# Kernel tuning notes

Hardware: AMD Instinct MI355X
Metric: run time of the kernel (lower is better)

The kernel has to match this reference:

```python
"""Hybrid decoder block (post-norm, DeepNorm): two parallel causal token mixers
(HGRN2 gated linear recurrence with state expansion, MoBA block-sparse attention)
read the same post-normalised residual stream through one combined input projection,
are projected to D_MODEL per branch, merged by per-channel sigmoid gates and passed
through one output projection; then a SwiGLU FFN. Each sub-layer uses
x <- LayerNorm(alpha * x + sublayer(x)).

Inputs: x (BATCH, SEQ, D_MODEL) float32 plus per-layer weights (leading DEPTH axis)
and the HGRN2 lower-bound logits (DEPTH + 1, D_MODEL) shared by all layers.
Output: (BATCH, SEQ, D_MODEL).
"""
import jax
import jax.numpy as jnp
from jax import lax
import numpy as np

D_MODEL = 1024
BATCH = 4
SEQ = 4096
DEPTH = 1

HGRN_HEADS = 8
HGRN_DK = D_MODEL // HGRN_HEADS
HGRN_DV = D_MODEL // HGRN_HEADS
HGRN_CHUNK = 64
MOBA_HEADS = 8
MOBA_HD = D_MODEL // MOBA_HEADS
MOBA_BLOCK = 256
MOBA_TOPK = 3
MOBA_QCHUNK = 16
ROPE_THETA = 10000.0
D_FF = ((8 * D_MODEL + 3 * 256 - 1) // (3 * 256)) * 256
N_PROJ = 2 * HGRN_HEADS * HGRN_DK + 2 * HGRN_HEADS * HGRN_DV + 3 * MOBA_HEADS * MOBA_HD + 2 * D_MODEL
DN_ALPHA = (2.0 * DEPTH) ** 0.25
DN_BETA = (8.0 * DEPTH) ** -0.25
LN_EPS = 1e-5
RMS_EPS = 1e-6


def layer_norm(x, w, b):
    xf = x.astype(jnp.float32)
    mu = jnp.mean(xf, axis=-1, keepdims=True)
    var = jnp.mean(jnp.square(xf - mu), axis=-1, keepdims=True)
    y = (xf - mu) * lax.rsqrt(var + LN_EPS) * w.astype(jnp.float32) + b.astype(jnp.float32)
    return y.astype(x.dtype)


def rms_norm(x, w):
    xf = x.astype(jnp.float32)
    y = xf * lax.rsqrt(jnp.mean(jnp.square(xf), axis=-1, keepdims=True) + RMS_EPS)
    return y * w.astype(jnp.float32)


def apply_rope(t):
    S, hd = t.shape[1], t.shape[-1]
    half = hd // 2
    inv_freq = ROPE_THETA ** (-jnp.arange(half, dtype=jnp.float32) / half)
    ang = jnp.arange(S, dtype=jnp.float32)[:, None] * inv_freq[None, :]
    cos = jnp.cos(ang)[None, :, None, :]
    sin = jnp.sin(ang)[None, :, None, :]
    tf = t.astype(jnp.float32)
    t1, t2 = tf[..., :half], tf[..., half:]
    return jnp.concatenate([t1 * cos - t2 * sin, t2 * cos + t1 * sin], axis=-1).astype(t.dtype)


def hgrn2_mixer(q, f_logit, inp, lb):
    B, S, H, dk = q.shape
    dv = inp.shape[-1]
    C = HGRN_CHUNK
    nc = S // C
    lb = lb.reshape(H, dk)
    z = f_logit.astype(jnp.float32)
    log_f = jnp.logaddexp(jnp.log(lb), jnp.log1p(-lb) + jax.nn.log_sigmoid(z))
    k = (1.0 - lb) * jax.nn.sigmoid(-z)
    qf = jax.nn.silu(q.astype(jnp.float32))
    v = inp.astype(jnp.float32)

    def to_chunks(t):
        return t.reshape(B, nc, C, H, t.shape[-1]).transpose(1, 0, 3, 2, 4)

    causal = jnp.tril(jnp.ones((C, C), dtype=bool))[:, :, None]

    def step(state, xs):
        qc, kc, vc, lfc = xs
        G = jnp.cumsum(lfc, axis=2)
        diff = G[:, :, :, None, :] - G[:, :, None, :, :]
        decay = jnp.exp(jnp.where(causal, diff, -jnp.inf))
        scores = jnp.einsum('bhtsd,bhtd,bhsd->bhts', decay, qc, kc)
        o = jnp.einsum('bhts,bhsv->bhtv', scores, vc) + jnp.einsum('bhtd,bhdv->bhtv', qc * jnp.exp(G), state)
        g_last = G[:, :, -1, :]
        new_state = jnp.exp(g_last)[..., None] * state + jnp.einsum(
            'bhsd,bhsv->bhdv', kc * jnp.exp(g_last[:, :, None, :] - G), vc)
        return new_state, o

    s0 = jnp.zeros((B, H, dk, dv), jnp.float32)
    _, o = lax.scan(step, s0, (to_chunks(qf), to_chunks(k), to_chunks(v), to_chunks(log_f)))
    return o.transpose(1, 0, 3, 2, 4).reshape(B, S, H, dv)


def moba_attention(q, k, v):
    B, S, H, hd = q.shape
    BLK = MOBA_BLOCK
    QC = MOBA_QCHUNK
    nb = -(-S // BLK)
    Sp = nb * BLK
    nq = S // QC
    topk = min(MOBA_TOPK, nb)
    scale = hd ** -0.5
    qh = q.transpose(0, 2, 1, 3)
    pad = ((0, 0), (0, 0), (0, Sp - S), (0, 0))
    kb = jnp.pad(k.transpose(0, 2, 1, 3), pad).reshape(B, H, nb, BLK, hd)
    vb = jnp.pad(v.transpose(0, 2, 1, 3), pad).reshape(B, H, nb, BLK, hd)
    k_mean = jnp.mean(kb.astype(jnp.float32), axis=3)
    gate = jnp.einsum('bhsd,bhnd->bhsn', qh.astype(jnp.float32), k_mean)
    own = jnp.arange(S) // BLK
    past = jnp.arange(nb)[None, :] < own[:, None]
    gate = jnp.where(past, gate, -jnp.inf)
    _, sel = lax.top_k(gate, topk)

    q_ch = qh.reshape(B, H, nq, QC, hd).transpose(2, 0, 1, 3, 4)
    sel_ch = sel.reshape(B, H, nq, QC, topk).transpose(2, 0, 1, 3, 4)
    gather = jax.vmap(jax.vmap(lambda blocks, ix: blocks[ix]))

    def attend(args):
        ci, qc, sc = args
        start = ci * QC
        qpos = start + jnp.arange(QC)
        ob = start // BLK
        kpos = ob * BLK + jnp.arange(BLK)
        k_own = lax.dynamic_index_in_dim(kb, ob, axis=2, keepdims=False)
        v_own = lax.dynamic_index_in_dim(vb, ob, axis=2, keepdims=False)
        k_sel = gather(kb, sc)
        v_sel = gather(vb, sc)
        s_sel = jnp.einsum('bhqd,bhqnkd->bhqnk', qc, k_sel).astype(jnp.float32) * scale
        valid = sc < (qpos // BLK)[:, None]
        s_sel = jnp.where(valid[..., None], s_sel, -jnp.inf).reshape(B, H, QC, topk * BLK)
        s_own = jnp.einsum('bhqd,bhkd->bhqk', qc, k_own).astype(jnp.float32) * scale
        s_own = jnp.where(kpos[None, :] <= qpos[:, None], s_own, -jnp.inf)
        p = jax.nn.softmax(jnp.concatenate([s_sel, s_own], axis=-1), axis=-1).astype(qc.dtype)
        p_sel = p[..., :topk * BLK].reshape(B, H, QC, topk, BLK)
        p_own = p[..., topk * BLK:]
        return (jnp.einsum('bhqnk,bhqnkd->bhqd', p_sel, v_sel)
                + jnp.einsum('bhqk,bhkd->bhqd', p_own, v_own))

    o = lax.map(attend, (jnp.arange(nq), q_ch, sel_ch))
    return o.transpose(1, 0, 3, 2, 4).reshape(B, S, H, hd)


def hybrid_layer(x, w_in, lb, hgrn_norm_w, w_branch_a, w_branch_b, b_gate, w_out,
                 ln1_w, ln1_b, w_ffn_in, w_ffn_down, ln2_w, ln2_b):
    B, S, D = x.shape
    proj = jnp.einsum('bsd,dn->bsn', x, w_in)
    sizes = (HGRN_HEADS * HGRN_DK, HGRN_HEADS * HGRN_DK, HGRN_HEADS * HGRN_DV, HGRN_HEADS * HGRN_DV,
             MOBA_HEADS * MOBA_HD, MOBA_HEADS * MOBA_HD, MOBA_HEADS * MOBA_HD, 2 * D_MODEL)
    offsets = np.cumsum(sizes)[:-1].tolist()
    hq, hf, hi, hg, mq, mk, mv, gate_logits = jnp.split(proj, offsets, axis=-1)

    o_a = hgrn2_mixer(hq.reshape(B, S, HGRN_HEADS, HGRN_DK), hf.reshape(B, S, HGRN_HEADS, HGRN_DK),
                      hi.reshape(B, S, HGRN_HEADS, HGRN_DV), lb)
    y_a = rms_norm(o_a, hgrn_norm_w.reshape(HGRN_HEADS, HGRN_DV)) * jax.nn.silu(
        hg.reshape(B, S, HGRN_HEADS, HGRN_DV).astype(jnp.float32))
    y_a = y_a.reshape(B, S, HGRN_HEADS * HGRN_DV).astype(x.dtype)

    q_b = apply_rope(mq.reshape(B, S, MOBA_HEADS, MOBA_HD))
    k_b = apply_rope(mk.reshape(B, S, MOBA_HEADS, MOBA_HD))
    y_b = moba_attention(q_b, k_b, mv.reshape(B, S, MOBA_HEADS, MOBA_HD)).reshape(B, S, MOBA_HEADS * MOBA_HD)

    z_a = jnp.einsum('bsc,cd->bsd', y_a, w_branch_a)
    z_b = jnp.einsum('bsc,cd->bsd', y_b, w_branch_b)
    g_a, g_b = jnp.split(jax.nn.sigmoid(gate_logits + b_gate), 2, axis=-1)
    mixed = jnp.einsum('bsc,cd->bsd', g_a * z_a + g_b * z_b, w_out)
    x = layer_norm(DN_ALPHA * x + mixed, ln1_w, ln1_b)

    h = jnp.einsum('bsd,df->bsf', x, w_ffn_in)
    h_gate, h_up = jnp.split(h, 2, axis=-1)
    y = jnp.einsum('bsf,fd->bsd', jax.nn.silu(h_gate) * h_up, w_ffn_down)
    return layer_norm(DN_ALPHA * x + y, ln2_w, ln2_b)


def setup_inputs(seed: int = 0) -> dict:
    key = jax.random.key(seed)
    ks = jax.random.split(key, 16)

    def nrm(k, shape, scale):
        return jax.random.normal(k, shape, jnp.float32) * scale

    d_a = HGRN_HEADS * HGRN_DV
    d_b = MOBA_HEADS * MOBA_HD
    return {
        'x': nrm(ks[0], (BATCH, SEQ, D_MODEL), 1.0),
        'w_in': nrm(ks[1], (DEPTH, D_MODEL, N_PROJ), D_MODEL ** -0.5),
        'lb_logits': nrm(ks[2], (DEPTH + 1, HGRN_HEADS * HGRN_DK), 0.1),
        'hgrn_norm_w': 1.0 + nrm(ks[3], (DEPTH, d_a), 0.02),
        'w_branch_a': nrm(ks[4], (DEPTH, d_a, D_MODEL), d_a ** -0.5),
        'w_branch_b': nrm(ks[5], (DEPTH, d_b, D_MODEL), d_b ** -0.5),
        'b_gate': nrm(ks[6], (DEPTH, 2 * D_MODEL), 0.1),
        'w_out': nrm(ks[7], (DEPTH, D_MODEL, D_MODEL), D_MODEL ** -0.5 * DN_BETA),
        'ln1_w': 1.0 + nrm(ks[8], (DEPTH, D_MODEL), 0.02),
        'ln1_b': nrm(ks[9], (DEPTH, D_MODEL), 0.02),
        'w_ffn_in': nrm(ks[10], (DEPTH, D_MODEL, 2 * D_FF), D_MODEL ** -0.5),
        'w_ffn_down': nrm(ks[11], (DEPTH, D_FF, D_MODEL), D_FF ** -0.5 * DN_BETA),
        'ln2_w': 1.0 + nrm(ks[12], (DEPTH, D_MODEL), 0.02),
        'ln2_b': nrm(ks[13], (DEPTH, D_MODEL), 0.02),
    }


def reference(x, w_in, lb_logits, hgrn_norm_w, w_branch_a, w_branch_b, b_gate, w_out,
              ln1_w, ln1_b, w_ffn_in, w_ffn_down, ln2_w, ln2_b):
    lower_bounds = jnp.cumsum(jax.nn.softmax(lb_logits.astype(jnp.float32), axis=0), axis=0)
    h = x
    for l in range(DEPTH):
        h = hybrid_layer(h, w_in[l], lower_bounds[l], hgrn_norm_w[l], w_branch_a[l], w_branch_b[l],
                         b_gate[l], w_out[l], ln1_w[l], ln1_b[l], w_ffn_in[l], w_ffn_down[l],
                         ln2_w[l], ln2_b[l])
    return h
```

## Files before the change

kernel.hip:

```cpp
#include <hip/hip_runtime.h>
#include <hip/hip_cooperative_groups.h>
#include <cstdio>
namespace cg = cooperative_groups;

#define LAS __attribute__((address_space(3)))
typedef unsigned short bf16_t;
typedef short bf16x8 __attribute__((ext_vector_type(8)));
typedef short s16x4 __attribute__((ext_vector_type(4)));
typedef float f32x4 __attribute__((ext_vector_type(4)));
typedef unsigned u32x4 __attribute__((ext_vector_type(4)));
typedef unsigned u32x2 __attribute__((ext_vector_type(2)));
typedef _Float16 h16x8 __attribute__((ext_vector_type(8)));

#ifndef N_LAUNCH_MODE
#define N_LAUNCH_MODE 1
#endif

constexpr int T_ = 16384, D_ = 1024, S_ = 4096, DFF = 2816;
constexpr float DN_ALPHA = 1.189207115002721f;
constexpr size_t MB = 1u << 20;
constexpr size_t O_XB = 0, O_MM = 0, O_WIN = 32 * MB, O_WBR = 50 * MB, O_WOUT = 54 * MB, O_WFI = 56 * MB, O_WFD = 67 * MB,
                 O_COS = 73 * MB, O_SIN = 74 * MB, O_KM = 75 * MB, O_LB = 75 * MB + 256 * 1024, O_GT = 75 * MB + 512 * 1024, O_SEG = 76 * MB,
                 O_QF = 92 * MB, O_LF = 124 * MB, O_VH = 156 * MB, O_SG = 188 * MB, O_YA = 220 * MB,
                 O_MQ = 92 * MB, O_MK = 124 * MB, O_MV = 156 * MB, O_YB = 188 * MB, O_R1 = 92 * MB, O_X1B = 220 * MB, O_ACT = 76 * MB, O_R2 = 164 * MB;
// ... 151 lines not shown
                    for (int m = 0; m < 4; ++m) {
                        const size_t off = (size_t)(row0 + ai * 128 + m * 16) * 1024 + cs;
                        f32x4 v0 = acc[ai][bj][m][0], v1 = acc[ai][bj][m][1];
                        if (seg == 1) {
                            h16x8 hv;
#pragma unroll
                            for (int j = 0; j < 4; ++j) { hv[j] = (_Float16)__logf(l0[j] + (1.0f - l0[j]) * sigmoidf_(v0[j])); hv[4 + j] = (_Float16)__logf(l1[j] + (1.0f - l1[j]) * sigmoidf_(v1[j])); }
                            *(h16x8*)(LF + off) = hv;
                        } else {
                            if (seg == 0 || seg == 3) {
#pragma unroll
                                for (int j = 0; j < 4; ++j) { v0[j] = siluf_(v0[j]); v1[j] = siluf_(v1[j]); } }
                            const u32x4 pk = pack8(v0, v1);
                            if (seg == 0) *(u32x4*)(QF + off) = pk; else if (seg == 2) *(u32x4*)(VH + off) = pk; else *(u32x4*)(SG + off) = pk;
                        }
                        __builtin_amdgcn_sched_barrier(0);
                    }
            }
        } else {
            const int c = (u.pn - 16) * 128 + wc * 32 + 8 * fq;
            const f32x4 ba0 = *(const f32x4*)(bg + c), ba1 = *(const f32x4*)(bg + c + 4), bb0 = *(const f32x4*)(bg + 1024 + c), bb1 = *(const f32x4*)(bg + 1024 + c + 4);
#pragma unroll
            for (int ai = 0; ai < 2; ++ai)
#pragma unroll
                for (int m = 0; m < 4; ++m) {
                    const size_t off = (size_t)(row0 + ai * 128 + m * 16) * 1024 + c;
                    f32x4 a0, a1, r0, r1;
#pragma unroll
                    for (int j = 0; j < 4; ++j) {
                        a0[j] = sigmoidf_(acc[ai][0][m][0][j] + ba0[j]); a1[j] = sigmoidf_(acc[ai][0][m][1][j] + ba1[j]);
                        r0[j] = sigmoidf_(acc[ai][1][m][0][j] + bb0[j]) / a0[j]; r1[j] = sigmoidf_(acc[ai][1][m][1][j] + bb1[j]) / a1[j]; }
                    *(u32x4*)(GA + off) = pack8(a0, a1); *(u32x4*)(GR + off) = pack8(r0, r1); __builtin_amdgcn_sched_barrier(0);
                }
        }
    }
};
struct EpiProjB {
    static constexpr bool HAS_MID = false;
    bf16_t* MQ; bf16_t* MK; bf16_t* MV; float* KM; const float* COS; const float* SIN;
    __device__ __forceinline__ void mid(Acc&, const Unit&, int, int, int, int) const {}
    __device__ __forceinline__ void operator()(const Acc& acc, const Unit& u, int wr, int wc, int fr, int fq) const {
        const int row0 = u.pm * 256 + wr * 64 + fr, seg = u.pn >> 2;
        if (seg == 2) {
            const int cs0 = (u.pn & 3) * 256 + wc * 32 + 8 * fq;
#pragma unroll
            for (int bj = 0; bj < 2; ++bj)
#pragma unroll
                for (int ai = 0; ai < 2; ++ai)
#pragma unroll
                    for (int m = 0; m < 4; ++m)
                        *(u32x4*)(MV + (size_t)(row0 + ai * 128 + m * 16) * 1024 + cs0 + bj * 128) = pack8(acc[ai][bj][m][0], acc[ai][bj][m][1]);
        } else {
            const int head = 2 * (u.pn & 3) + (wc >> 1), i0 = 32 * (wc & 1) + 8 * fq;
            const float sc = seg == 0 ? 0.08838834764831845f * 1.4426950408889634f : 1.0f;
            f32x4 s1a = {0.f, 0.f, 0.f, 0.f}, s1b = s1a, s2a = s1a, s2b = s1a;
#pragma unroll
            for (int ai = 0; ai < 2; ++ai)
#pragma unroll
                for (int m = 0; m < 4; ++m) {
                    const int row = row0 + ai * 128 + m * 16, pos = row & (S_ - 1);
                    const f32x4 c0 = *(const f32x4*)(COS + pos * 64 + i0), c1 = *(const f32x4*)(COS + pos * 64 + i0 + 4);
                    const f32x4 n0 = *(const f32x4*)(SIN + pos * 64 + i0), n1 = *(const f32x4*)(SIN + pos * 64 + i0 + 4);
                    const f32x4 x1a = acc[ai][0][m][0], x1b = acc[ai][0][m][1], x2a = acc[ai][1][m][0], x2b = acc[ai][1][m][1];
                    f32x4 o1a = (x1a * c0 - x2a * n0) * sc, o1b = (x1b * c1 - x2b * n1) * sc, o2a = (x2a * c0 + x1a * n0) * sc, o2b = (x2b * c1 + x1b * n1) * sc;
                    const size_t off = (size_t)row * 1024 + head * 128 + i0;
                    if (seg == 0) { *(u32x4*)(MQ + off) = pack8(o1a, o1b); *(u32x4*)(MQ + off + 64) = pack8(o2a, o2b); }
                    else { *(u32x4*)(MK + off) = pack8(o1a, o1b); *(u32x4*)(MK + off + 64) = pack8(o2a, o2b); }
                    s1a += o1a; s1b += o1b; s2a += o2a; s2b += o2b;
                    asm volatile("" : "+v"(s1a), "+v"(s1b), "+v"(s2a), "+v"(s2b));
                    __builtin_amdgcn_sched_barrier(0);
                }
            if (seg == 1) {
#pragma unroll
                for (int sh = 1; sh < 16; sh <<= 1)
#pragma unroll
                    for (int j = 0; j < 4; ++j) { s1a[j] += __shfl_xor(s1a[j], sh); s1b[j] += __shfl_xor(s1b[j], sh); s2a[j] += __shfl_xor(s2a[j], sh); s2b[j] += __shfl_xor(s2b[j], sh); }
                if (fr == 0) {
                    float* km = KM + ((size_t)((u.pm >> 4) * 8 + head) * 16 + (u.pm & 15)) * 128 + i0;
#pragma unroll
                    for (int j = 0; j < 4; ++j) { atomicAdd(km + j, s1a[j] * (1.0f / 256.0f)); atomicAdd(km + 4 + j, s1b[j] * (1.0f / 256.0f)); atomicAdd(km + 64 + j, s2a[j] * (1.0f / 256.0f)); atomicAdd(km + 68 + j, s2b[j] * (1.0f / 256.0f)); }
                }
            }
        }
    }
};
struct EpiBranch {
    static constexpr bool HAS_MID = true;
    const bf16_t* GA; const bf16_t* GR; bf16_t* MM;
    __device__ __forceinline__ void mid(Acc& acc, const Unit& u, int wr, int wc, int fr, int fq) const {
        int row0 = u.pm * 256 + wr * 64 + fr; const int c0 = u.pn * 256 + wc * 32 + 8 * fq;
        asm volatile("" : "+v"(row0));
#pragma unroll
        for (int ai = 0; ai < 2; ++ai)
#pragma unroll
            for (int m = 0; m < 4; ++m)
#pragma unroll
                for (int bj = 0; bj < 2; ++bj) {
                    const u32x4 w = *(const u32x4*)(GR + (size_t)(row0 + ai * 128 + m * 16) * 1024 + c0 + bj * 128);
                    acc[ai][bj][m][0] *= (f32x4){bflo(w.x), bfhi(w.x), bflo(w.y), bfhi(w.y)}; acc[ai][bj][m][1] *= (f32x4){bflo(w.z), bfhi(w.z), bflo(w.w), bfhi(w.w)}; __builtin_amdgcn_sched_barrier(0);
                }
    }
    __device__ __forceinline__ void operator()(const Acc& acc, const Unit& u, int wr, int wc, int fr, int fq) const {
        const int row0 = u.pm * 256 + wr * 64 + fr, c0 = u.pn * 256 + wc * 32 + 8 * fq;
#pragma unroll
        for (int ai = 0; ai < 2; ++ai)
#pragma unroll
            for (int m = 0; m < 4; ++m)
// ... 210 lines not shown
#pragma unroll
            for (int r = 0; r < 4; ++r) eg[r] = EG[16 * wid + 4 * g + r];
#pragma unroll
            for (int vt = 0; vt < 8; ++vt) {
                f32x4 L = st[vt];
#pragma unroll
                for (int kk = 0; kk < 2; ++kk) { const bf16x8 vb = *(const LAS bf16x8*)(lds + HVT + (16 * vt + fr) * 144 + (32 * kk + 8 * g) * 2); L = mfma16(ka[kk], vb, L); }
#pragma unroll
                for (int r = 0; r < 4; ++r) st[vt][r] = eg[r] * L[r];
            }
        }
        if (FULL) {
            __syncthreads();
            const int ttl = wid & 3, tq = 16 * ttl + fr;
            float ss = 0.f;
#pragma unroll
            for (int i = 0; i < 4; ++i) {
                const int vt = 4 * (wid >> 2) + i; f32x4 o = oacc[i];
#pragma unroll
                for (int kk = 0; kk < 2; ++kk) {
                    const bf16x8 va = *(const LAS bf16x8*)(lds + HVT + (16 * vt + fr) * 144 + (32 * kk + 8 * g) * 2);
                    const bf16x8 pb = *(const LAS bf16x8*)(lds + HP + tq * 144 + (32 * kk + 8 * g) * 2);
                    o = mfma16(va, pb, o);
                }
                oacc[i] = o; ss += o[0] * o[0] + o[1] * o[1] + o[2] * o[2] + o[3] * o[3];
            }
            ss += __shfl_xor(ss, 16); ss += __shfl_xor(ss, 32);
            if (g == 0) RS[(wid >> 2) * 64 + tq] = ss;
            __syncthreads();
            const float rn = rsqrtf((RS[tq] + RS[64 + tq]) * (1.0f / 128.0f) + 1e-6f);
            const float* nw = a.in[3] + col0;
#pragma unroll
            for (int i = 0; i < 4; ++i) {
                const int v0 = 16 * (4 * (wid >> 2) + i) + 4 * g;
                const size_t off = (size_t)(t0 + tq) * 1024 + col0 + v0;
                const u32x2 sg = *(const u32x2*)(SG + off); const f32x4 w4 = *(const f32x4*)(nw + v0);
                u32x2 w; w.x = cvt_pk_bf16(oacc[i][0] * rn * w4[0] * bflo(sg.x), oacc[i][1] * rn * w4[1] * bfhi(sg.x));
                w.y = cvt_pk_bf16(oacc[i][2] * rn * w4[2] * bflo(sg.y), oacc[i][3] * rn * w4[3] * bfhi(sg.y));
                *(u32x2*)(YA + off) = w;
            }
        }
    }
    if (!FULL) {
        float* sp = SEG + (size_t)item * 16384;
#pragma unroll
        for (int vt = 0; vt < 8; ++vt)
#pragma unroll
            for (int r = 0; r < 4; ++r) sp[(16 * wid + 4 * g + r) * 128 + 16 * vt + fr] = st[vt][r];
        if (tg == 0) GT[item * 128 + d] = gsum;
    }
    __syncthreads();
}

constexpr int MKM = 0, MSEL = 8192, MKB = 9216, MVB = MKB + 2 * 17408, KST = 272, VST = 288;
template <int OFF> __device__ __forceinline__ s16x4 tr_read(unsigned vb) { s16x4 r; asm volatile("ds_read_b64_tr_b16 %0, %1 offset:%2" : "=&v"(r) : "v"(vb), "i"(OFF) : "memory"); return r; }
template <int C, int VT0> __device__ __forceinline__ void pv_quad(f32x4 (&O)[2][8], unsigned vb, const bf16x8 (&pf)[2][2]) {
    const s16x4 a0 = tr_read<(32 * C) * VST + 32 * (VT0 + 0)>(vb), b0 = tr_read<(32 * C + 16) * VST + 32 * (VT0 + 0)>(vb);
    const s16x4 a1 = tr_read<(32 * C) * VST + 32 * (VT0 + 1)>(vb), b1 = tr_read<(32 * C + 16) * VST + 32 * (VT0 + 1)>(vb);
    const s16x4 a2 = tr_read<(32 * C) * VST + 32 * (VT0 + 2)>(vb), b2 = tr_read<(32 * C + 16) * VST + 32 * (VT0 + 2)>(vb);
    const s16x4 a3 = tr_read<(32 * C) * VST + 32 * (VT0 + 3)>(vb), b3 = tr_read<(32 * C + 16) * VST + 32 * (VT0 + 3)>(vb);
    asm volatile("s_waitcnt lgkmcnt(0)" ::: "memory");
    __builtin_amdgcn_sched_barrier(0);
    const bf16x8 v0 = {a0[0], a0[1], a0[2], a0[3], b0[0], b0[1], b0[2], b0[3]}, v1 = {a1[0], a1[1], a1[2], a1[3], b1[0], b1[1], b1[2], b1[3]};
    const bf16x8 v2 = {a2[0], a2[1], a2[2], a2[3], b2[0], b2[1], b2[2], b2[3]}, v3 = {a3[0], a3[1], a3[2], a3[3], b3[0], b3[1], b3[2], b3[3]};
#pragma unroll
    for (int qs = 0; qs < 2; ++qs) {
        O[qs][VT0 + 0] = mfma16(v0, pf[qs][C], O[qs][VT0 + 0]); O[qs][VT0 + 1] = mfma16(v1, pf[qs][C], O[qs][VT0 + 1]);
        O[qs][VT0 + 2] = mfma16(v2, pf[qs][C], O[qs][VT0 + 2]); O[qs][VT0 + 3] = mfma16(v3, pf[qs][C], O[qs][VT0 + 3]);
    }
}
__device__ __forceinline__ void moba_item(LAS unsigned char* lds, const Args& a, int b, int h, int j) {
    unsigned char* ws = a.ws;
    int tid_ = threadIdx.x; asm volatile("" : "+v"(tid_));
    const int tid = tid_, wid = tid >> 6, lane = tid & 63, fr = lane & 15, g = lane >> 4;
    const bf16_t* MQ = (const bf16_t*)(ws + O_MQ); const bf16_t* MK = (const bf16_t*)(ws + O_MK); const bf16_t* MV = (const bf16_t*)(ws + O_MV);
    bf16_t* YB = (bf16_t*)(ws + O_YB); const float* KMg = (const float*)(ws + O_KM) + (size_t)(b * 8 + h) * 2048;
    const int tokb = b * S_, qrow0 = tokb + 256 * j, col0 = h * 128;
    LAS float* KM = (LAS float*)(lds + MKM); LAS unsigned* SEL = (LAS unsigned*)(lds + MSEL);
    *(LAS f32x4*)(lds + MKM + tid * 16) = *(const f32x4*)(KMg + tid * 4);
    __syncthreads();
    {
        const int q = tid >> 1, half = tid & 1;
        const bf16_t* qp = MQ + (size_t)(qrow0 + q) * 1024 + col0 + 64 * half;
        u32x4 qw[8];
#pragma unroll
        for (int i = 0; i < 8; ++i) qw[i] = *(const u32x4*)(qp + 8 * i);
        float b0 = -INFINITY, b1 = -INFINITY, b2 = -INFINITY; int i0 = -1, i1 = -1, i2 = -1;
        for (int n = 0; n < j; ++n) {
            const LAS float* kp = KM + n * 128 + 64 * half; float s = 0.f;
#pragma unroll
            for (int i = 0; i < 8; ++i) { const f32x4 ka = *(const LAS f32x4*)(kp + 8 * i), kb = *(const LAS f32x4*)(kp + 8 * i + 4);
                s += bflo(qw[i].x) * ka[0] + bfhi(qw[i].x) * ka[1] + bflo(qw[i].y) * ka[2] + bfhi(qw[i].y) * ka[3] + bflo(qw[i].z) * kb[0] + bfhi(qw[i].z) * kb[1] + bflo(qw[i].w) * kb[2] + bfhi(qw[i].w) * kb[3]; }
            s += __shfl_xor(s, 1);
            if (s > b0) { b2 = b1; i2 = i1; b1 = b0; i1 = i0; b0 = s; i0 = n; }
            else if (s > b1) { b2 = b1; i2 = i1; b1 = s; i1 = n; }
            else if (s > b2) { b2 = s; i2 = n; }
        }
        unsigned m = 0; if (i0 >= 0) m |= 1u << i0; if (i1 >= 0) m |= 1u << i1; if (i2 >= 0) m |= 1u << i2;
        if (half == 0) SEL[q] = m;
    }
    __syncthreads();
    bf16x8 qf[2][4]; unsigned selm[2]; f32x4 O[2][8]; float mrow[2], lrow[2];
#pragma unroll
    for (int qs = 0; qs < 2; ++qs) {
        const int t = 32 * wid + 16 * qs + fr;
#pragma unroll
        for (int kk = 0; kk < 4; ++kk) qf[qs][kk] = *(const bf16x8*)(MQ + (size_t)(qrow0 + t) * 1024 + col0 + 32 * kk + 8 * g);
        selm[qs] = SEL[t]; mrow[qs] = -INFINITY; lrow[qs] = 0.f;
#pragma unroll
        for (int vt = 0; vt < 8; ++vt) O[qs][vt] = (f32x4){0.f, 0.f, 0.f, 0.f};
    }
    const int ntile = 4 * (j + 1);
    const int lr = tid >> 3, lc = tid & 7;
    u32x4 kreg0, kreg1, vreg0, vreg1;
#define gload(it_) do { const size_t rb = (size_t)(tokb + 64 * (it_) + lr) * 1024 + col0 + 8 * lc; \
        kreg0 = *(const u32x4*)(MK + rb); kreg1 = *(const u32x4*)(MK + rb + 64); vreg0 = *(const u32x4*)(MV + rb); vreg1 = *(const u32x4*)(MV + rb + 64); } while (0)
#define lstore(buf_) do { *(LAS u32x4*)(lds + MKB + (buf_) * 17408 + lr * KST + 16 * lc) = kreg0; *(LAS u32x4*)(lds + MKB + (buf_) * 17408 + lr * KST + 16 * lc + 128) = kreg1; \
        *(LAS u32x4*)(lds + MVB + (buf_) * 18432 + lr * VST + 16 * lc) = vreg0; *(LAS u32x4*)(lds + MVB + (buf_) * 18432 + lr * VST + 16 * lc + 128) = vreg1; } while (0)
    gload(0); lstore(0);
    __syncthreads();
    for (int it = 0; it < ntile; ++it) {
        const int buf = it & 1, n = it >> 2, kt = it & 3;
        if (it + 1 < ntile) gload(it + 1);
        const bool own = (n == j);
        const bool sel0 = own || ((selm[0] >> n) & 1u), sel1 = own || ((selm[1] >> n) & 1u);
        const bool active = own ? (kt <= (wid >> 1)) : (__ballot(sel0 || sel1) != 0ull);
        if (active) {
            f32x4 s[2][4];
            const unsigned kb = MKB + buf * 17408;
#pragma unroll
            for (int at = 0; at < 4; ++at) {
                bf16x8 kf[4];
#pragma unroll
                for (int kk = 0; kk < 4; ++kk) kf[kk] = *(const LAS bf16x8*)(lds + kb + (16 * at + fr) * KST + (32 * kk + 8 * g) * 2);
#pragma unroll
                for (int qs = 0; qs < 2; ++qs) { f32x4 c = {0.f, 0.f, 0.f, 0.f};
#pragma unroll
                    for (int kk = 0; kk < 4; ++kk) c = mfma16(kf[kk], qf[qs][kk], c);
                    s[qs][at] = c; }
            }
            bf16x8 pf[2][2];
#pragma unroll
            for (int qs = 0; qs < 2; ++qs) {
                const bool sl = qs == 0 ? sel0 : sel1;
                const int qpos = 32 * wid + 16 * qs + fr;
                float mx = -INFINITY;
#pragma unroll
                for (int at = 0; at < 4; ++at)
#pragma unroll
                    for (int r = 0; r < 4; ++r) {
                        const int kpos = 64 * kt + 16 * at + 4 * g + r;
                        const bool ok = own ? (kpos <= qpos) : sl;
                        const float v = ok ? s[qs][at][r] : -INFINITY;
                        s[qs][at][r] = v; mx = fmaxf(mx, v);
                    }
                mx = fmaxf(mx, __shfl_xor(mx, 16)); mx = fmaxf(mx, __shfl_xor(mx, 32));
                const float mnew = fmaxf(mrow[qs], mx);
                const float msafe = mnew == -INFINITY ? 0.f : mnew;
                const float alpha = exp2f(mrow[qs] - msafe);
                mrow[qs] = mnew;
                float ps = 0.f; float p[4][4];
#pragma unroll
                for (int at = 0; at < 4; ++at)
#pragma unroll
                    for (int r = 0; r < 4; ++r) { p[at][r] = exp2f(s[qs][at][r] - msafe); ps += p[at][r]; }
                lrow[qs] = lrow[qs] * alpha + ps;
#pragma unroll
                for (int vt = 0; vt < 8; ++vt) O[qs][vt] *= alpha;
#pragma unroll
                for (int c = 0; c < 2; ++c) {
                    const unsigned w0 = cvt_pk_bf16(p[2 * c][0], p[2 * c][1]), w1 = cvt_pk_bf16(p[2 * c][2], p[2 * c][3]), w2 = cvt_pk_bf16(p[2 * c + 1][0], p[2 * c + 1][1]), w3 = cvt_pk_bf16(p[2 * c + 1][2], p[2 * c + 1][3]);
                    const u32x4 w = {w0, w1, w2, w3}; pf[qs][c] = __builtin_bit_cast(bf16x8, w);
                }
            }
            const unsigned vb = (unsigned)(MVB + buf * 18432 + (4 * g + (fr >> 2)) * VST + 8 * (fr & 3));
            pv_quad<0, 0>(O, vb, pf); pv_quad<0, 4>(O, vb, pf); pv_quad<1, 0>(O, vb, pf); pv_quad<1, 4>(O, vb, pf);
        }
        if (it + 1 < ntile) lstore(buf ^ 1);
        __syncthreads();
    }
#pragma unroll
    for (int qs = 0; qs < 2; ++qs) {
        float l = lrow[qs]; l += __shfl_xor(l, 16); l += __shfl_xor(l, 32);
        const float inv = 1.0f / l;
        const int t = 32 * wid + 16 * qs + fr;
        bf16_t* yp = YB + (size_t)(qrow0 + t) * 1024 + col0 + 4 * g;
#pragma unroll
        for (int vt = 0; vt < 8; ++vt) { u32x2 w; w.x = cvt_pk_bf16(O[qs][vt][0] * inv, O[qs][vt][1] * inv); w.y = cvt_pk_bf16(O[qs][vt][2] * inv, O[qs][vt][3] * inv); *(u32x2*)(yp + 16 * vt) = w; }
    }
    __syncthreads();
}

__device__ __forceinline__ void ln_phase(const float* src, const float* w, const float* bsh, float* dstf, bf16_t* dstb) {
    int tid_ = threadIdx.x; asm volatile("" : "+v"(tid_));
    const int tid = tid_, wid = tid >> 6, lane = tid & 63;
    for (int row = blockIdx.x * 8 + wid; row < T_; row += gridDim.x * 8) {
        const float* p = src + (size_t)row * 1024;
        f32x4 v[4]; float s = 0.f;
#pragma unroll
        for (int i = 0; i < 4; ++i) { v[i] = *(const f32x4*)(p + 256 * i + 4 * lane); s += v[i][0] + v[i][1] + v[i][2] + v[i][3]; }
#pragma unroll
        for (int sh = 1; sh < 64; sh <<= 1) s += __shfl_xor(s, sh);
        const float mu = s * (1.0f / 1024.0f); float q = 0.f;
#pragma unroll
        for (int i = 0; i < 4; ++i) { v[i] -= mu; q += v[i][0] * v[i][0] + v[i][1] * v[i][1] + v[i][2] * v[i][2] + v[i][3] * v[i][3]; }
#pragma unroll
        for (int sh = 1; sh < 64; sh <<= 1) q += __shfl_xor(q, sh);
        const float rs = rsqrtf(q * (1.0f / 1024.0f) + 1e-5f);
#pragma unroll
        for (int i = 0; i < 4; ++i) {
            const int c = 256 * i + 4 * lane;
            const f32x4 y = v[i] * rs * *(const f32x4*)(w + c) + *(const f32x4*)(bsh + c);
            *(f32x4*)(dstf + (size_t)row * 1024 + c) = y;
            if (dstb) { u32x2 o; o.x = cvt_pk_bf16(y[0], y[1]); o.y = cvt_pk_bf16(y[2], y[3]); *(u32x2*)(dstb + (size_t)row * 1024 + c) = o; }
        }
    }
}


#define XB_TMO      128
#define XB_XCNT(j)  (256  + 64 * (j))
#define XB_XSUB(j)  (1280 + 64 * (j))
#define XB_XGEN(j)  (2304 + 64 * (j))
#define XB_TOP      3328
#define XB_TOPGEN   3392
#define XCD_BAR_WORDS 3456
#define XB_SPIN_CAP (1u << 18)
__device__ __forceinline__ unsigned xb_ld(unsigned* p)              { return __hip_atomic_load(p, __ATOMIC_RELAXED, __HIP_MEMORY_SCOPE_AGENT); }
__device__ __forceinline__ unsigned xb_add(unsigned* p, unsigned v) { return __hip_atomic_fetch_add(p, v, __ATOMIC_RELAXED, __HIP_MEMORY_SCOPE_AGENT); }
__device__ __forceinline__ unsigned xb_xcc_id() { return (unsigned)__builtin_amdgcn_s_getreg((3 << 11) | 20) & 0xFu; }
#define XB_SPIN(cond, bar) do { unsigned _sp = 0; while (cond) { __builtin_amdgcn_s_sleep(1); \
    if ((++_sp & 255u) == 0u) { if (xb_ld(&(bar)[XB_TMO])) break; if (_sp > XB_SPIN_CAP) { atomicAdd(&(bar)[XB_TMO], 1u); break; } } } } while (0)
struct XcdBarrier { unsigned* bar; unsigned x; volatile LAS unsigned* st; };
__device__ __forceinline__ XcdBarrier xcd_barrier_post(unsigned* bar, volatile LAS unsigned* st) {
    XcdBarrier b; b.bar = bar; b.x = xb_xcc_id(); b.st = st;
    if (threadIdx.x == 0) (void)xb_add(&bar[XB_XCNT(b.x)], 1u);
    return b;
}
__device__ __forceinline__ void xcd_barrier_complete(unsigned* bar, unsigned x, unsigned& nloc, unsigned& nx) {
    const unsigned G = gridDim.x * gridDim.y * gridDim.z;
    unsigned sum, cnt, mine, sp = 0u;
    for (;;) {
        sum = 0u; cnt = 0u; mine = 0u;
// ... 104 lines not shown
```

Before: 1.348 ms.

## Rewrite MoBA attention item with 32x32 MFMA, pipelined K/V tiles and lazy rescaling

Replaces the MoBA attention inner loop with a 32x32x16 MFMA formulation. K and V tiles are double-buffered in swizzled LDS, and the QK^T of one tile overlaps the softmax and PV of the previous tile through a software pipeline. Online softmax now skips the rescale unless the running max grows past a threshold, and the softmax scale moves from the Q projection epilogue into the exponent. This is meant to raise MFMA utilisation and hide global-load latency. The trade-offs are higher register pressure, per-element bf16 output stores, and the loss of the old skip for inactive causal tiles, since every tile is now computed.

New measurement: 1.268 ms. -5.9%, faster.

```diff
diff --git a/kernel.hip b/kernel.hip
--- a/kernel.hip
+++ b/kernel.hip
@@ -227,7 +227,7 @@
                         *(u32x4*)(MV + (size_t)(row0 + ai * 128 + m * 16) * 1024 + cs0 + bj * 128) = pack8(acc[ai][bj][m][0], acc[ai][bj][m][1]);
         } else {
             const int head = 2 * (u.pn & 3) + (wc >> 1), i0 = 32 * (wc & 1) + 8 * fq;
-            const float sc = seg == 0 ? 0.08838834764831845f * 1.4426950408889634f : 1.0f;
+            const float sc = 1.0f;
             f32x4 s1a = {0.f, 0.f, 0.f, 0.f}, s1b = s1a, s2a = s1a, s2b = s1a;
 #pragma unroll
             for (int ai = 0; ai < 2; ++ai)
@@ -544,32 +544,100 @@
     __syncthreads();
 }
 
-constexpr int MKM = 0, MSEL = 8192, MKB = 9216, MVB = MKB + 2 * 17408, KST = 272, VST = 288;
-template <int OFF> __device__ __forceinline__ s16x4 tr_read(unsigned vb) { s16x4 r; asm volatile("ds_read_b64_tr_b16 %0, %1 offset:%2" : "=&v"(r) : "v"(vb), "i"(OFF) : "memory"); return r; }
-template <int C, int VT0> __device__ __forceinline__ void pv_quad(f32x4 (&O)[2][8], unsigned vb, const bf16x8 (&pf)[2][2]) {
-    const s16x4 a0 = tr_read<(32 * C) * VST + 32 * (VT0 + 0)>(vb), b0 = tr_read<(32 * C + 16) * VST + 32 * (VT0 + 0)>(vb);
-    const s16x4 a1 = tr_read<(32 * C) * VST + 32 * (VT0 + 1)>(vb), b1 = tr_read<(32 * C + 16) * VST + 32 * (VT0 + 1)>(vb);
-    const s16x4 a2 = tr_read<(32 * C) * VST + 32 * (VT0 + 2)>(vb), b2 = tr_read<(32 * C + 16) * VST + 32 * (VT0 + 2)>(vb);
-    const s16x4 a3 = tr_read<(32 * C) * VST + 32 * (VT0 + 3)>(vb), b3 = tr_read<(32 * C + 16) * VST + 32 * (VT0 + 3)>(vb);
-    asm volatile("s_waitcnt lgkmcnt(0)" ::: "memory");
-    __builtin_amdgcn_sched_barrier(0);
-    const bf16x8 v0 = {a0[0], a0[1], a0[2], a0[3], b0[0], b0[1], b0[2], b0[3]}, v1 = {a1[0], a1[1], a1[2], a1[3], b1[0], b1[1], b1[2], b1[3]};
-    const bf16x8 v2 = {a2[0], a2[1], a2[2], a2[3], b2[0], b2[1], b2[2], b2[3]}, v3 = {a3[0], a3[1], a3[2], a3[3], b3[0], b3[1], b3[2], b3[3]};
-#pragma unroll
-    for (int qs = 0; qs < 2; ++qs) {
-        O[qs][VT0 + 0] = mfma16(v0, pf[qs][C], O[qs][VT0 + 0]); O[qs][VT0 + 1] = mfma16(v1, pf[qs][C], O[qs][VT0 + 1]);
-        O[qs][VT0 + 2] = mfma16(v2, pf[qs][C], O[qs][VT0 + 2]); O[qs][VT0 + 3] = mfma16(v3, pf[qs][C], O[qs][VT0 + 3]);
-    }
-}
+namespace att {
+typedef float f32x16 __attribute__((ext_vector_type(16)));
+constexpr int SHM_V = 16384, SHM_K = 16384, OFF_K = 2 * SHM_V, OFF_WS = 2 * SHM_V + 2 * SHM_K, OFF_KM = OFF_WS + 2048, OFF_SEL = OFF_KM + 8192;
+constexpr float SCALE = 0.088388347648318440f, THR = 8.f;
+#define KSWZ(row, colB) ((row) * 256 + ((colB) ^ (((row) & 7) << 4)))
+#define SBAR() __builtin_amdgcn_sched_barrier(0)
+__device__ __forceinline__ int crow(int r, int hi) { return (r & 3) + 8 * (r >> 2) + 4 * hi; }
+__device__ __forceinline__ unsigned cvtpk(float lo, float hi) { unsigned r; asm volatile("v_cvt_pk_bf16_f32 %0, %1, %2" : "=v"(r) : "v"(lo), "v"(hi)); return r; }
+__device__ __forceinline__ void partialSM(f32x16& p0, f32x16& p1, float& m_reg, float& mn, float& alpha, int tile, int j, unsigned selm, int wid, int r32, int hi) {
+  constexpr float C = SCALE * 1.4426950408889634f;
+  const int n = tile >> 2, kt = tile & 3;
+  if (n < j) {
+    if (!((selm >> n) & 1u)) {
+#pragma unroll
+      for (int r = 0; r < 16; ++r) { p0[r] = -INFINITY; p1[r] = -INFINITY; } }
+  } else if (64 * kt + 63 > 32 * wid) {
+    const int qpos = 32 * wid + r32;
+#pragma unroll
+    for (int r = 0; r < 16; ++r) { const int kp = 64 * kt + crow(r, hi); if (kp > qpos) p0[r] = -INFINITY; if (kp + 32 > qpos) p1[r] = -INFINITY; }
+  }
+  float pmax = p0[0];
+#pragma unroll
+  for (int r = 1; r < 16; ++r) pmax = fmaxf(pmax, p0[r]);
+#pragma unroll
+  for (int r = 0; r < 16; ++r) pmax = fmaxf(pmax, p1[r]);
+  { auto rr = __builtin_amdgcn_permlane32_swap(__float_as_uint(pmax), __float_as_uint(pmax), false, false);
+    pmax = fmaxf(__uint_as_float(rr[0]), __uint_as_float(rr[1])); }
+  if (__builtin_expect(__all(pmax - m_reg <= THR / SCALE), 1)) { mn = m_reg; alpha = 1.f; }
+  else { mn = fmaxf(m_reg, pmax); alpha = __builtin_amdgcn_exp2f((m_reg - mn) * C); m_reg = mn; }
+  const float mnC = -mn * C;
+#pragma unroll
+  for (int r = 0; r < 16; ++r) p0[r] = fmaf(p0[r], C, mnC);
+#pragma unroll
+  for (int r = 0; r < 16; ++r) p1[r] = fmaf(p1[r], C, mnC);
+#pragma unroll
+  for (int r = 0; r < 16; ++r) p0[r] = __builtin_amdgcn_exp2f(p0[r]);
+}
+__device__ __forceinline__ void finishSM(f32x16& p0, f32x16& p1, float alpha, float& l_reg, bf16x8& pa0, bf16x8& pa1, bf16x8& pa2, bf16x8& pa3) {
+#pragma unroll
+  for (int r = 0; r < 16; ++r) p1[r] = __builtin_amdgcn_exp2f(p1[r]);
+  float ps = 0;
+#pragma unroll
+  for (int r = 0; r < 16; ++r) ps += p0[r];
+#pragma unroll
+  for (int r = 0; r < 16; ++r) ps += p1[r];
+  { auto rr = __builtin_amdgcn_permlane32_swap(__float_as_uint(ps), __float_as_uint(ps), false, false);
+    ps = __uint_as_float(rr[0]) + __uint_as_float(rr[1]); }
+  l_reg = l_reg * alpha + ps;
+#define PK4(P, BASE, OUT) do { unsigned a0 = cvtpk(P[BASE + 0], P[BASE + 1]), a1 = cvtpk(P[BASE + 2], P[BASE + 3]);   \
+    unsigned b0 = cvtpk(P[BASE + 4], P[BASE + 5]), b1 = cvtpk(P[BASE + 6], P[BASE + 7]);                              \
+    auto r0 = __builtin_amdgcn_permlane32_swap(a0, b0, false, false); auto r1 = __builtin_amdgcn_permlane32_swap(a1, b1, false, false); \
+    u32x4 w = {r0[0], r1[0], r0[1], r1[1]}; OUT = __builtin_bit_cast(bf16x8, w); } while (0)
+  PK4(p0, 0, pa0); PK4(p0, 8, pa1); PK4(p1, 0, pa2); PK4(p1, 8, pa3);
+#undef PK4
+}
+__device__ __forceinline__ void qkt(f32x16& p0, f32x16& p1, LAS const unsigned char* Ks, const bf16x8 (&qr)[8], int r32, int hi) {
+  p0 = f32x16{}; p1 = f32x16{};
+#pragma unroll
+  for (int d0 = 0; d0 < 8; ++d0) { const int cb = (d0 * 16 + hi * 8) * 2;
+    const bf16x8 b0 = *(LAS const bf16x8*)(Ks + KSWZ(r32, cb));
+    const bf16x8 b1 = *(LAS const bf16x8*)(Ks + KSWZ(32 + r32, cb));
+    p0 = __builtin_amdgcn_mfma_f32_32x32x16_bf16(b0, qr[d0], p0, 0, 0, 0);
+    p1 = __builtin_amdgcn_mfma_f32_32x32x16_bf16(b1, qr[d0], p1, 0, 0, 0); }
+}
+__device__ __forceinline__ int v_st(int k, int c) { const int kk = (k & ~0xC) | ((k & 4) << 1) | ((k & 8) >> 1); return ((kk >> 3) * 4 + (c >> 5)) * 512 + ((kk & 7) * 32 + (c & 31)) * 2; }
+__device__ __forceinline__ int v_rd_base(int lane) { return ((lane & 3) << 3) | (((lane >> 2) & 3) << 6) | (((lane >> 4) & 1) << 5) | (((lane >> 5) & 1) << 8); }
+constexpr int v_rd_off(int d0, int ks, int half) { return d0 * 512 + ks * 4096 + half * 2048; }
+template <int OFF> __device__ __forceinline__ s16x4 tr_read(int vb) { s16x4 r; asm volatile("ds_read_b64_tr_b16 %0, %1 offset:%2" : "=&v"(r) : "v"(vb), "i"(OFF) : "memory"); return r; }
+template <int D0> __device__ __forceinline__ void pv_one(f32x16& od, int vb, bf16x8 pa0, bf16x8 pa1, bf16x8 pa2, bf16x8 pa3) {
+  const s16x4 l0 = tr_read<v_rd_off(D0, 0, 0)>(vb), h0 = tr_read<v_rd_off(D0, 0, 1)>(vb), l1 = tr_read<v_rd_off(D0, 1, 0)>(vb), h1 = tr_read<v_rd_off(D0, 1, 1)>(vb);
+  const s16x4 l2 = tr_read<v_rd_off(D0, 2, 0)>(vb), h2 = tr_read<v_rd_off(D0, 2, 1)>(vb), l3 = tr_read<v_rd_off(D0, 3, 0)>(vb), h3 = tr_read<v_rd_off(D0, 3, 1)>(vb);
+  asm volatile("s_waitcnt lgkmcnt(0)" ::: "memory"); SBAR();
+#define PK(L, H) (bf16x8){L[0], L[1], L[2], L[3], H[0], H[1], H[2], H[3]}
+  od = __builtin_amdgcn_mfma_f32_32x32x16_bf16(pa0, PK(l0, h0), od, 0, 0, 0);
+  od = __builtin_amdgcn_mfma_f32_32x32x16_bf16(pa1, PK(l1, h1), od, 0, 0, 0);
+  od = __builtin_amdgcn_mfma_f32_32x32x16_bf16(pa2, PK(l2, h2), od, 0, 0, 0);
+  od = __builtin_amdgcn_mfma_f32_32x32x16_bf16(pa3, PK(l3, h3), od, 0, 0, 0);
+#undef PK
+}
+__device__ __forceinline__ void pv_d0(f32x16 (&o)[4], int vb, bf16x8 pa0, bf16x8 pa1, bf16x8 pa2, bf16x8 pa3) {
+  pv_one<0>(o[0], vb, pa0, pa1, pa2, pa3); pv_one<1>(o[1], vb, pa0, pa1, pa2, pa3); pv_one<2>(o[2], vb, pa0, pa1, pa2, pa3); pv_one<3>(o[3], vb, pa0, pa1, pa2, pa3);
+}
+}
+
 __device__ __forceinline__ void moba_item(LAS unsigned char* lds, const Args& a, int b, int h, int j) {
-    unsigned char* ws = a.ws;
+    using namespace att;
+    unsigned char* ws_ = a.ws;
     int tid_ = threadIdx.x; asm volatile("" : "+v"(tid_));
-    const int tid = tid_, wid = tid >> 6, lane = tid & 63, fr = lane & 15, g = lane >> 4;
-    const bf16_t* MQ = (const bf16_t*)(ws + O_MQ); const bf16_t* MK = (const bf16_t*)(ws + O_MK); const bf16_t* MV = (const bf16_t*)(ws + O_MV);
-    bf16_t* YB = (bf16_t*)(ws + O_YB); const float* KMg = (const float*)(ws + O_KM) + (size_t)(b * 8 + h) * 2048;
+    const int tid = tid_, wid = __builtin_amdgcn_readfirstlane(tid >> 6), lane = tid & 63, r32 = lane & 31, hi = lane >> 5;
+    const bf16_t* MQ = (const bf16_t*)(ws_ + O_MQ); const bf16_t* MK = (const bf16_t*)(ws_ + O_MK); const bf16_t* MV = (const bf16_t*)(ws_ + O_MV);
+    bf16_t* YB = (bf16_t*)(ws_ + O_YB); const float* KMg = (const float*)(ws_ + O_KM) + (size_t)(b * 8 + h) * 2048;
     const int tokb = b * S_, qrow0 = tokb + 256 * j, col0 = h * 128;
-    LAS float* KM = (LAS float*)(lds + MKM); LAS unsigned* SEL = (LAS unsigned*)(lds + MSEL);
-    *(LAS f32x4*)(lds + MKM + tid * 16) = *(const f32x4*)(KMg + tid * 4);
+    LAS float* KM = (LAS float*)(lds + OFF_KM); LAS unsigned* SEL = (LAS unsigned*)(lds + OFF_SEL);
+    *(LAS f32x4*)(lds + OFF_KM + tid * 16) = *(const f32x4*)(KMg + tid * 4);
     __syncthreads();
     {
         const int q = tid >> 1, half = tid & 1;
@@ -592,95 +660,70 @@
         if (half == 0) SEL[q] = m;
     }
     __syncthreads();
-    bf16x8 qf[2][4]; unsigned selm[2]; f32x4 O[2][8]; float mrow[2], lrow[2];
-#pragma unroll
-    for (int qs = 0; qs < 2; ++qs) {
-        const int t = 32 * wid + 16 * qs + fr;
-#pragma unroll
-        for (int kk = 0; kk < 4; ++kk) qf[qs][kk] = *(const bf16x8*)(MQ + (size_t)(qrow0 + t) * 1024 + col0 + 32 * kk + 8 * g);
-        selm[qs] = SEL[t]; mrow[qs] = -INFINITY; lrow[qs] = 0.f;
-#pragma unroll
-        for (int vt = 0; vt < 8; ++vt) O[qs][vt] = (f32x4){0.f, 0.f, 0.f, 0.f};
-    }
-    const int ntile = 4 * (j + 1);
-    const int lr = tid >> 3, lc = tid & 7;
-    u32x4 kreg0, kreg1, vreg0, vreg1;
-#define gload(it_) do { const size_t rb = (size_t)(tokb + 64 * (it_) + lr) * 1024 + col0 + 8 * lc; \
-        kreg0 = *(const u32x4*)(MK + rb); kreg1 = *(const u32x4*)(MK + rb + 64); vreg0 = *(const u32x4*)(MV + rb); vreg1 = *(const u32x4*)(MV + rb + 64); } while (0)
-#define lstore(buf_) do { *(LAS u32x4*)(lds + MKB + (buf_) * 17408 + lr * KST + 16 * lc) = kreg0; *(LAS u32x4*)(lds + MKB + (buf_) * 17408 + lr * KST + 16 * lc + 128) = kreg1; \
-        *(LAS u32x4*)(lds + MVB + (buf_) * 18432 + lr * VST + 16 * lc) = vreg0; *(LAS u32x4*)(lds + MVB + (buf_) * 18432 + lr * VST + 16 * lc + 128) = vreg1; } while (0)
-    gload(0); lstore(0);
+    const unsigned selm = SEL[32 * wid + r32];
+    LAS unsigned char* V_lds = lds; LAS unsigned char* K_lds = lds + OFF_K;
+    LAS float* wsl = (LAS float*)(lds + OFF_WS) + wid * 64; LAS float* li_l = wsl; LAS float* al_l = wsl + 32;
+    float m_reg = -1e30f, l_reg = 0; f32x16 o[4] = {}; bf16x8 qr[8];
+    const bf16_t* Qw = MQ + (size_t)(qrow0 + wid * 32 + r32) * 1024 + col0 + hi * 8;
+#pragma unroll
+    for (int d0 = 0; d0 < 8; ++d0) qr[d0] = *(const bf16x8*)(Qw + d0 * 16);
+    const int sr = tid >> 4, sc = (tid & 15) * 8, vst0 = v_st(sr, sc), vst1 = v_st(32 + sr, sc);
+    const int vb0 = (int)(unsigned)(uintptr_t)V_lds + v_rd_base(lane);
+    const bf16_t* Kh = MK + (size_t)tokb * 1024 + col0; const bf16_t* Vh = MV + (size_t)tokb * 1024 + col0;
+    bf16x8 vsA0, vsA1, ksA0, ksA1, vsB0, vsB1, ksB0, ksB1;
+#define SLOADA(k0) do { vsA0 = *(const bf16x8*)(Vh + (size_t)((k0) + sr) * 1024 + sc); vsA1 = *(const bf16x8*)(Vh + (size_t)((k0) + 32 + sr) * 1024 + sc); \
+    ksA0 = *(const bf16x8*)(Kh + (size_t)((k0) + sr) * 1024 + sc); ksA1 = *(const bf16x8*)(Kh + (size_t)((k0) + 32 + sr) * 1024 + sc); } while (0)
+#define SLOADB(k0) do { vsB0 = *(const bf16x8*)(Vh + (size_t)((k0) + sr) * 1024 + sc); vsB1 = *(const bf16x8*)(Vh + (size_t)((k0) + 32 + sr) * 1024 + sc); \
+    ksB0 = *(const bf16x8*)(Kh + (size_t)((k0) + sr) * 1024 + sc); ksB1 = *(const bf16x8*)(Kh + (size_t)((k0) + 32 + sr) * 1024 + sc); } while (0)
+#define SWRITEA(bb) do { *(LAS bf16x8*)(V_lds + (bb) * SHM_V + vst0) = vsA0; *(LAS bf16x8*)(V_lds + (bb) * SHM_V + vst1) = vsA1; const int kc = sc * 2; \
+    *(LAS bf16x8*)(K_lds + (bb) * SHM_K + KSWZ(sr, kc)) = ksA0; *(LAS bf16x8*)(K_lds + (bb) * SHM_K + KSWZ(32 + sr, kc)) = ksA1; } while (0)
+#define SWRITEB(bb) do { *(LAS bf16x8*)(V_lds + (bb) * SHM_V + vst0) = vsB0; *(LAS bf16x8*)(V_lds + (bb) * SHM_V + vst1) = vsB1; const int kc = sc * 2; \
+    *(LAS bf16x8*)(K_lds + (bb) * SHM_K + KSWZ(sr, kc)) = ksB0; *(LAS bf16x8*)(K_lds + (bb) * SHM_K + KSWZ(32 + sr, kc)) = ksB1; } while (0)
+#define SWAIT() asm volatile("s_waitcnt vmcnt(4)" ::: "memory")
+#define RESC(a_) do { if (__any((a_) < 1.f)) { if (hi == 0) al_l[r32] = (a_); asm volatile("s_waitcnt lgkmcnt(0)" ::: "memory"); \
+    _Pragma("unroll") for (int d = 0; d < 4; ++d) _Pragma("unroll") for (int r = 0; r < 16; ++r) o[d][r] *= al_l[crow(r, hi)]; } } while (0)
+    f32x16 pA0, pA1, pB0, pB1; float mnA, mnB, alA, alB; bf16x8 pa0, pa1, pa2, pa3; const int NT = 4 * (j + 1);
+    SLOADA(0); asm volatile("s_waitcnt vmcnt(0)" ::: "memory"); SWRITEA(0); __syncthreads();
+    qkt(pA0, pA1, K_lds, qr, r32, hi); partialSM(pA0, pA1, m_reg, mnA, alA, 0, j, selm, wid, r32, hi);
+    SLOADB(64); if (2 < NT) SLOADA(128);
+    SWAIT(); SWRITEB(1); __syncthreads();
+    for (int t = 1; t + 1 < NT; t += 2) {
+        SBAR(); qkt(pB0, pB1, K_lds + SHM_K, qr, r32, hi);
+        finishSM(pA0, pA1, alA, l_reg, pa0, pa1, pa2, pa3); SBAR();
+        SLOADB((t + 2) * 64); SBAR();
+        pv_d0(o, vb0, pa0, pa1, pa2, pa3); partialSM(pB0, pB1, m_reg, mnB, alB, t, j, selm, wid, r32, hi);
+        __syncthreads(); SWAIT(); SWRITEA(0);
+        RESC(alB); __syncthreads();
+        SBAR(); qkt(pA0, pA1, K_lds, qr, r32, hi);
+        finishSM(pB0, pB1, alB, l_reg, pa0, pa1, pa2, pa3); SBAR();
+        if (t + 3 < NT) SLOADA((t + 3) * 64); SBAR();
+        pv_d0(o, vb0 + SHM_V, pa0, pa1, pa2, pa3); partialSM(pA0, pA1, m_reg, mnA, alA, t + 1, j, selm, wid, r32, hi);
+        __syncthreads(); SWAIT(); SWRITEB(1);
+        RESC(alA); __syncthreads();
+    }
+    SBAR(); qkt(pB0, pB1, K_lds + SHM_K, qr, r32, hi);
+    finishSM(pA0, pA1, alA, l_reg, pa0, pa1, pa2, pa3); SBAR();
+    pv_d0(o, vb0, pa0, pa1, pa2, pa3); partialSM(pB0, pB1, m_reg, mnB, alB, NT - 1, j, selm, wid, r32, hi);
+    __syncthreads(); RESC(alB);
+    finishSM(pB0, pB1, alB, l_reg, pa0, pa1, pa2, pa3); SBAR();
+    pv_d0(o, vb0 + SHM_V, pa0, pa1, pa2, pa3);
+    if (hi == 0) li_l[r32] = l_reg; asm volatile("s_waitcnt lgkmcnt(0)" ::: "memory");
+    float rli[16];
+#pragma unroll
+    for (int r = 0; r < 16; ++r) rli[r] = __builtin_amdgcn_rcpf(li_l[crow(r, hi)]);
+    bf16_t* Ow = YB + (size_t)(qrow0 + wid * 32) * 1024 + col0;
+#pragma unroll
+    for (int r = 0; r < 16; ++r) { const int orow = crow(r, hi);
+#pragma unroll
+        for (int d0 = 0; d0 < 4; ++d0) Ow[(size_t)orow * 1024 + d0 * 32 + r32] = (bf16_t)(cvt_pk_bf16(o[d0][r] * rli[r], 0.f) & 0xffffu); }
+    asm volatile("s_waitcnt vmcnt(0)" ::: "memory");
     __syncthreads();
-    for (int it = 0; it < ntile; ++it) {
-        const int buf = it & 1, n = it >> 2, kt = it & 3;
-        if (it + 1 < ntile) gload(it + 1);
-        const bool own = (n == j);
-        const bool sel0 = own || ((selm[0] >> n) & 1u), sel1 = own || ((selm[1] >> n) & 1u);
-        const bool active = own ? (kt <= (wid >> 1)) : (__ballot(sel0 || sel1) != 0ull);
-        if (active) {
-            f32x4 s[2][4];
-            const unsigned kb = MKB + buf * 17408;
-#pragma unroll
-            for (int at = 0; at < 4; ++at) {
-                bf16x8 kf[4];
-#pragma unroll
-                for (int kk = 0; kk < 4; ++kk) kf[kk] = *(const LAS bf16x8*)(lds + kb + (16 * at + fr) * KST + (32 * kk + 8 * g) * 2);
-#pragma unroll
-                for (int qs = 0; qs < 2; ++qs) { f32x4 c = {0.f, 0.f, 0.f, 0.f};
-#pragma unroll
-                    for (int kk = 0; kk < 4; ++kk) c = mfma16(kf[kk], qf[qs][kk], c);
-                    s[qs][at] = c; }
-            }
-            bf16x8 pf[2][2];
-#pragma unroll
-            for (int qs = 0; qs < 2; ++qs) {
-                const bool sl = qs == 0 ? sel0 : sel1;
-                const int qpos = 32 * wid + 16 * qs + fr;
-                float mx = -INFINITY;
-#pragma unroll
-                for (int at = 0; at < 4; ++at)
-#pragma unroll
-                    for (int r = 0; r < 4; ++r) {
-                        const int kpos = 64 * kt + 16 * at + 4 * g + r;
-                        const bool ok = own ? (kpos <= qpos) : sl;
-                        const float v = ok ? s[qs][at][r] : -INFINITY;
-                        s[qs][at][r] = v; mx = fmaxf(mx, v);
-                    }
-                mx = fmaxf(mx, __shfl_xor(mx, 16)); mx = fmaxf(mx, __shfl_xor(mx, 32));
-                const float mnew = fmaxf(mrow[qs], mx);
-                const float msafe = mnew == -INFINITY ? 0.f : mnew;
-                const float alpha = exp2f(mrow[qs] - msafe);
-                mrow[qs] = mnew;
-                float ps = 0.f; float p[4][4];
-#pragma unroll
-                for (int at = 0; at < 4; ++at)
-#pragma unroll
-                    for (int r = 0; r < 4; ++r) { p[at][r] = exp2f(s[qs][at][r] - msafe); ps += p[at][r]; }
-                lrow[qs] = lrow[qs] * alpha + ps;
-#pragma unroll
-                for (int vt = 0; vt < 8; ++vt) O[qs][vt] *= alpha;
-#pragma unroll
-                for (int c = 0; c < 2; ++c) {
-                    const unsigned w0 = cvt_pk_bf16(p[2 * c][0], p[2 * c][1]), w1 = cvt_pk_bf16(p[2 * c][2], p[2 * c][3]), w2 = cvt_pk_bf16(p[2 * c + 1][0], p[2 * c + 1][1]), w3 = cvt_pk_bf16(p[2 * c + 1][2], p[2 * c + 1][3]);
-                    const u32x4 w = {w0, w1, w2, w3}; pf[qs][c] = __builtin_bit_cast(bf16x8, w);
-                }
-            }
-            const unsigned vb = (unsigned)(MVB + buf * 18432 + (4 * g + (fr >> 2)) * VST + 8 * (fr & 3));
-            pv_quad<0, 0>(O, vb, pf); pv_quad<0, 4>(O, vb, pf); pv_quad<1, 0>(O, vb, pf); pv_quad<1, 4>(O, vb, pf);
-        }
-        if (it + 1 < ntile) lstore(buf ^ 1);
-        __syncthreads();
-    }
-#pragma unroll
-    for (int qs = 0; qs < 2; ++qs) {
-        float l = lrow[qs]; l += __shfl_xor(l, 16); l += __shfl_xor(l, 32);
-        const float inv = 1.0f / l;
-        const int t = 32 * wid + 16 * qs + fr;
-        bf16_t* yp = YB + (size_t)(qrow0 + t) * 1024 + col0 + 4 * g;
-#pragma unroll
-        for (int vt = 0; vt < 8; ++vt) { u32x2 w; w.x = cvt_pk_bf16(O[qs][vt][0] * inv, O[qs][vt][1] * inv); w.y = cvt_pk_bf16(O[qs][vt][2] * inv, O[qs][vt][3] * inv); *(u32x2*)(yp + 16 * vt) = w; }
-    }
-    __syncthreads();
+#undef SLOADA
+#undef SLOADB
+#undef SWRITEA
+#undef SWRITEB
+#undef SWAIT
+#undef RESC
 }
 
 __device__ __forceinline__ void ln_phase(const float* src, const float* w, const float* bsh, float* dstf, bf16_t* dstb) {
```
